# Kernel tuning notes

Measured on AMD Instinct MI355X. Metric: run time of the kernel, lower is better.

## Reference

```python
"""One hybrid decoder layer with parallel head groups (Hymba-style integration).

Inputs:
  x : (BATCH, SEQ, D_MODEL) residual stream
  c : (BATCH, D_MODEL) per-sequence conditioning vector (speaker / style / task)
Output:
  (BATCH, SEQ, D_MODEL) updated residual stream

Layer = macaron half-step SwiGLU FFN -> parallel hybrid token mixer
        (stick-breaking attention heads || Conformer convolution channel groups)
        -> macaron half-step SwiGLU FFN.
Every sub-layer: sandwich RMSNorm (pre and post) with adaLN shift/scale/gate from c.
"""
import jax, jax.numpy as jnp
from jax import lax

D_MODEL = 1024
BATCH = 4
SEQ = 8192
DEPTH = 1

ATTN_WIDTH = D_MODEL // 2
HEAD_DIM = 64
N_HEADS = ATTN_WIDTH // HEAD_DIM
CONV_WIDTH_CH = D_MODEL - ATTN_WIDTH
CONV_KERNEL = 31
D_FF = 2816
Q_BLOCK = 128
N_SUBLAYERS = 3
MIX_IN = 3 * ATTN_WIDTH + 2 * CONV_WIDTH_CH
RMS_EPS = 1e-6
LN_EPS = 1e-5


def rms_norm(x, g, eps=RMS_EPS):
    xf = x.astype(jnp.float32)
    y = xf * lax.rsqrt(jnp.mean(xf * xf, axis=-1, keepdims=True) + eps)
    return (y * g.astype(jnp.float32)).astype(x.dtype)


def layer_norm(x, g, b, eps=LN_EPS):
    xf = x.astype(jnp.float32)
    mu = jnp.mean(xf, axis=-1, keepdims=True)
    var = jnp.mean(jnp.square(xf - mu), axis=-1, keepdims=True)
    y = (xf - mu) * lax.rsqrt(var + eps)
    return (y * g.astype(jnp.float32) + b.astype(jnp.float32)).astype(x.dtype)


def modulate(h, shift, scale):
    return h * (1.0 + scale[:, None, :]) + shift[:, None, :]


def swiglu_ffn(h, w_in, w_out):
    gate, up = jnp.split(h @ w_in, 2, axis=-1)
    return (jax.nn.silu(gate) * up) @ w_out


def stick_breaking_attention(q, k, v):
    """q,k,v: (B,H,S,Dh). Strictly causal stick-breaking attention, no softmax, no positions.
    A[t,s] = sigmoid(z_ts) * prod_{s<j<t} (1 - sigmoid(z_tj)), z = q.k/sqrt(d), s < t.
    """
    seq = q.shape[2]
    scale = HEAD_DIM ** -0.5
    qf = q.astype(jnp.float32) * scale
    kf = k.astype(jnp.float32)
    vf = v.astype(jnp.float32)
    outs = []
    for start in range(0, seq, Q_BLOCK):
        end = start + Q_BLOCK
        q_blk = qf[:, :, start:end]
        k_ctx = kf[:, :, :end]
        v_ctx = vf[:, :, :end]
        z = jnp.einsum('bhqd,bhkd->bhqk', q_blk, k_ctx)
        q_pos = jnp.arange(start, end)[:, None]
        k_pos = jnp.arange(end)[None, :]
        strict = k_pos < q_pos
        log_one_minus = jnp.where(strict, jax.nn.log_sigmoid(-z), 0.0)
        after = lax.cumsum(log_one_minus, axis=3, reverse=True) - log_one_minus
        log_w = jax.nn.log_sigmoid(z) + after
        w = jnp.where(strict, jnp.exp(log_w), 0.0)
        outs.append(jnp.einsum('bhqk,bhkd->bhqd', w, v_ctx))
    return jnp.concatenate(outs, axis=2).astype(q.dtype)


def causal_depthwise_conv(u, w, b):
    y = lax.conv_general_dilated(
        u, w[:, None, :].astype(u.dtype), window_strides=(1,),
        padding=[(CONV_KERNEL - 1, 0)],
        dimension_numbers=('NWC', 'WIO', 'NWC'),
        feature_group_count=u.shape[-1])
    return y + b


def hybrid_mixer(h, w_in_mix, g_attn_out, conv_w, conv_b, conv_ln_g, conv_ln_b, w_out_mix):
    bsz, seq, _ = h.shape
    proj = h @ w_in_mix
    q, k, v, cv, cg = jnp.split(
        proj, [ATTN_WIDTH, 2 * ATTN_WIDTH, 3 * ATTN_WIDTH, 3 * ATTN_WIDTH + CONV_WIDTH_CH], axis=-1)

    def heads(t):
        return t.reshape(bsz, seq, N_HEADS, HEAD_DIM).transpose(0, 2, 1, 3)

    a = stick_breaking_attention(heads(q), heads(k), heads(v))
    a = rms_norm(a, g_attn_out[:, None, :])
    a = a.transpose(0, 2, 1, 3).reshape(bsz, seq, ATTN_WIDTH)

    u = cv * jax.nn.sigmoid(cg)
    u = causal_depthwise_conv(u, conv_w, conv_b)
    u = jax.nn.silu(layer_norm(u, conv_ln_g, conv_ln_b))

    return jnp.concatenate([a, u], axis=-1) @ w_out_mix


def sandwich_sublayer(x, g_pre, g_post, shift, scale, gate, res_w, fn):
    h = modulate(rms_norm(x, g_pre), shift, scale)
    y = rms_norm(fn(h), g_post)
    return x + res_w * (1.0 + gate[:, None, :]) * y


def setup_inputs(seed: int = 0) -> dict:
    key = jax.random.key(seed)
    ks = jax.random.split(key, 24)
    f32 = jnp.float32

    def nrm(k, shape, s):
        return jax.random.normal(k, shape, f32) * s

    def gain(k, n):
        return 1.0 + 0.02 * jax.random.normal(k, (n,), f32)

    return {
        "x": jax.random.normal(ks[0], (BATCH, SEQ, D_MODEL), f32),
        "c": jax.random.normal(ks[1], (BATCH, D_MODEL), f32),
        "w_ada": nrm(ks[2], (D_MODEL, 3 * N_SUBLAYERS * D_MODEL), 0.1 * D_MODEL ** -0.5),
        "b_ada": nrm(ks[3], (3 * N_SUBLAYERS * D_MODEL,), 0.02),
        "g_pre_ff1": gain(ks[4], D_MODEL),
        "g_post_ff1": gain(ks[5], D_MODEL),
        "ff1_w_in": nrm(ks[6], (D_MODEL, 2 * D_FF), D_MODEL ** -0.5),
        "ff1_w_out": nrm(ks[7], (D_FF, D_MODEL), D_FF ** -0.5),
        "g_pre_mix": gain(ks[8], D_MODEL),
        "g_post_mix": gain(ks[9], D_MODEL),
        "w_in_mix": nrm(ks[10], (D_MODEL, MIX_IN), D_MODEL ** -0.5),
        "g_attn_out": 1.0 + 0.02 * jax.random.normal(ks[11], (N_HEADS, HEAD_DIM), f32),
        "conv_w": nrm(ks[12], (CONV_KERNEL, CONV_WIDTH_CH), CONV_KERNEL ** -0.5),
        "conv_b": nrm(ks[13], (CONV_WIDTH_CH,), 0.02),
        "conv_ln_g": gain(ks[14], CONV_WIDTH_CH),
        "conv_ln_b": nrm(ks[15], (CONV_WIDTH_CH,), 0.02),
        "w_out_mix": nrm(ks[16], (D_MODEL, D_MODEL), D_MODEL ** -0.5),
        "g_pre_ff2": gain(ks[17], D_MODEL),
        "g_post_ff2": gain(ks[18], D_MODEL),
        "ff2_w_in": nrm(ks[19], (D_MODEL, 2 * D_FF), D_MODEL ** -0.5),
        "ff2_w_out": nrm(ks[20], (D_FF, D_MODEL), D_FF ** -0.5),
    }


def reference(x, c, w_ada, b_ada, g_pre_ff1, g_post_ff1, ff1_w_in, ff1_w_out,
              g_pre_mix, g_post_mix, w_in_mix, g_attn_out, conv_w, conv_b,
              conv_ln_g, conv_ln_b, w_out_mix, g_pre_ff2, g_post_ff2,
              ff2_w_in, ff2_w_out):
    mod = (jax.nn.silu(c) @ w_ada + b_ada).reshape(c.shape[0], N_SUBLAYERS, 3, D_MODEL)
    h = x
    for _layer in range(DEPTH):
        h = sandwich_sublayer(
            h, g_pre_ff1, g_post_ff1, mod[:, 0, 0], mod[:, 0, 1], mod[:, 0, 2], 0.5,
            lambda t: swiglu_ffn(t, ff1_w_in, ff1_w_out))
        h = sandwich_sublayer(
            h, g_pre_mix, g_post_mix, mod[:, 1, 0], mod[:, 1, 1], mod[:, 1, 2], 1.0,
            lambda t: hybrid_mixer(t, w_in_mix, g_attn_out, conv_w, conv_b,
                                   conv_ln_g, conv_ln_b, w_out_mix))
        h = sandwich_sublayer(
            h, g_pre_ff2, g_post_ff2, mod[:, 2, 0], mod[:, 2, 1], mod[:, 2, 2], 0.5,
            lambda t: swiglu_ffn(t, ff2_w_in, ff2_w_out))
    return h
```

## Files before the change

### kernel.hip

```cpp
#include <hip/hip_runtime.h>
#include <hip/hip_cooperative_groups.h>
#include <cstdio>
#include <cstdint>
namespace cg = cooperative_groups;
namespace pg8 {
#define PG8_LAS __attribute__((address_space(3)))
typedef unsigned short bf16_t;
typedef short bf16x8 __attribute__((ext_vector_type(8)));
typedef float f32x4 __attribute__((ext_vector_type(4)));
typedef unsigned u32x4 __attribute__((ext_vector_type(4)));
constexpr int BM = 256, BK = 64, HALF = 128, HTB = HALF * BK * 2  , STAGE_BYTES = 8 * HTB, NXCD = 8, WGM = 8;

__host__ __device__ __forceinline__ int lds_byte(int r, int c) { const int st = (r >> 4) * 2 + (c >> 5), rr = r & 15, cc = c & 31, ob = rr * 64 + cc * 2; return st * 1024 + (ob ^ (((ob >> 9) & 1) << 5)); }
__host__ __device__ __forceinline__ void stage_rc(int b, int& R, int& C) { const int st = b / 1024, sb = b % 1024, swz = sb ^ (((sb >> 9) & 1) << 5); R = (st >> 1) * 16 + swz / 64; C = (st & 1) * 32 + (swz % 64) / 2; }
__host__ __device__ __forceinline__ int perm32(int rho) { const int n = rho >> 4, i = rho & 15; return 8 * (i >> 2) + 4 * n + (i & 3); }

struct Unit { int pm, pn; };
struct Gemm { const bf16_t* A; const bf16_t* Bt; int M, N, K; };

struct StaticOrder {
    int nM, nN, nwg, G, c;
    __host__ __device__ void init(int M, int N, int G_, int c_) { nM = M / BM; nN = N / BM; nwg = nM * nN; G = G_; c = c_; }
    __host__ __device__ bool next(int i, Unit& u) const {
        const long L = (long)i * G + c; if (L >= nwg) return false;
        int wgid = (int)L; { const int q = nwg / NXCD, r = nwg % NXCD, xcd = wgid % NXCD, off = wgid / NXCD; wgid = (xcd < r ? xcd * (q + 1) : r * (q + 1) + (xcd - r) * q) + off; }
        const int nig = WGM * nN, gid = wgid / nig, fm = gid * WGM, gsz = (nM - fm) < WGM ? (nM - fm) : WGM;
        u.pm = fm + ((wgid % nig) % gsz); u.pn = (wgid % nig) / gsz; return true;
    }
    __device__ __forceinline__ void a_ready(const Unit&) const {}
    __device__ __forceinline__ void done(const Unit&) const {}
};

__device__ __forceinline__ unsigned cvt_pk_bf16(float lo, float hi) { unsigned r; asm volatile("v_cvt_pk_bf16_f32 %0, %1, %2" : "=v"(r) : "v"(lo), "v"(hi)); return r; }
typedef float f32x2 __attribute__((ext_vector_type(2)));
__device__ __forceinline__ float fast_sigmoid(float v) { return __builtin_amdgcn_rcpf(1.0f + __builtin_amdgcn_exp2f(-1.4426950408889634f * v)); }
struct EpiPlain {
    static constexpr bool PERM = true, AFTER_DRAIN = false;
    bf16_t* O; int ldc; float scale;
    __device__ __forceinline__ void operator()(const f32x4 (&acc)[2][2][4][2], const Unit& u, int wr, int wc, int fr, int fq) const {
        const int row0 = u.pm * BM + wr * 64 + fr, col0 = u.pn * BM + wc * 32 + 8 * fq;
#pragma unroll
        for (int ai = 0; ai < 2; ++ai)
#pragma unroll
            for (int m = 0; m < 4; ++m) { bf16_t* rowp = O + (size_t)(row0 + ai * HALF + m * 16) * ldc + col0;
#pragma unroll
                for (int bj = 0; bj < 2; ++bj) { const f32x4 v0 = acc[ai][bj][m][0] * scale, v1 = acc[ai][bj][m][1] * scale;
                    u32x4 w; w.x = cvt_pk_bf16(v0[0], v0[1]); w.y = cvt_pk_bf16(v0[2], v0[3]); w.z = cvt_pk_bf16(v1[0], v1[1]); w.w = cvt_pk_bf16(v1[2], v1[3]);
                    *(u32x4*)(rowp + bj * HALF) = w; } }
    }
};
struct EpiSwiGLU {
    static constexpr bool PERM = true, AFTER_DRAIN = false;
    bf16_t* O; int ldc;
    __device__ __forceinline__ void operator()(const f32x4 (&acc)[2][2][4][2], const Unit& u, int wr, int wc, int fr, int fq) const {
        const int row0 = u.pm * BM + wr * 64 + fr, col0 = u.pn * HALF + wc * 32 + 8 * fq;
#pragma unroll
        for (int ai = 0; ai < 2; ++ai)
#pragma unroll
            for (int m = 0; m < 4; ++m) { bf16_t* rowp = O + (size_t)(row0 + ai * HALF + m * 16) * ldc + col0;
                f32x4 r[2];
#pragma unroll
                for (int n = 0; n < 2; ++n) { const f32x4 g = acc[ai][0][m][n], up = acc[ai][1][m][n];
#pragma unroll
                    for (int e = 0; e < 4; ++e) r[n][e] = g[e] * fast_sigmoid(g[e]) * up[e]; }
                u32x4 w; w.x = cvt_pk_bf16(r[0][0], r[0][1]); w.y = cvt_pk_bf16(r[0][2], r[0][3]); w.z = cvt_pk_bf16(r[1][0], r[1][1]); w.w = cvt_pk_bf16(r[1][2], r[1][3]);
                *(u32x4*)rowp = w; }
    }
};
struct EpiMix {
    static constexpr bool PERM = true, AFTER_DRAIN = false;
    bf16_t *Q, *Kb, *U;
    __device__ __forceinline__ void operator()(const f32x4 (&acc)[2][2][4][2], const Unit& u, int wr, int wc, int fr, int fq) const {
        const int row0 = u.pm * BM + wr * 64 + fr;
        if (u.pn < 4) {
            bf16_t* base = (u.pn < 2) ? Q : Kb; const float sc = (u.pn < 2) ? 0.125f : 1.0f; const int col0 = (u.pn & 1) * BM + wc * 32 + 8 * fq;
#pragma unroll
            for (int ai = 0; ai < 2; ++ai)
#pragma unroll
                for (int m = 0; m < 4; ++m) { bf16_t* rowp = base + (size_t)(row0 + ai * HALF + m * 16) * 512 + col0;
#pragma unroll
                    for (int bj = 0; bj < 2; ++bj) { const f32x4 v0 = acc[ai][bj][m][0] * sc, v1 = acc[ai][bj][m][1] * sc;
                        u32x4 w; w.x = cvt_pk_bf16(v0[0], v0[1]); w.y = cvt_pk_bf16(v0[2], v0[3]); w.z = cvt_pk_bf16(v1[0], v1[1]); w.w = cvt_pk_bf16(v1[2], v1[3]);
                        *(u32x4*)(rowp + bj * HALF) = w; } }
        } else {
            const int col0 = (u.pn - 4) * HALF + wc * 32 + 8 * fq;
#pragma unroll
            for (int ai = 0; ai < 2; ++ai)
// ... 184 lines not shown
    } else if (mat == 1 || mat == 5) {
        const int nblk = D / 32, kb = r / nblk, nb = r % nblk, n0 = 32 * nb;
        bf16* dst = (bf16*)(ws + (mat == 1 ? WS_W1OUT : WS_W2OUT)) + (size_t)n0 * DFF;
        tr_item(in[mat == 1 ? 7 : 20], DFF, D, dst, scr, 64 * kb, n0, lane);
    } else if (mat == 2) {
        const int nblk = 2560 / 32, kb = r / nblk, nb = r % nblk, n0 = 32 * nb;
        bf16* dst;
        if (n0 < 1024) dst = (bf16*)(ws + WS_WMIXA) + (size_t)n0 * D;
        else if (n0 < 1536) dst = (bf16*)(ws + WS_WMIXV) + (size_t)(n0 - 1024) * D;
        else { const int c = n0 - 1536, bj = c / 512, cc = c % 512; dst = (bf16*)(ws + WS_WMIXA) + (size_t)(1024 + 256 * (cc / 128) + 128 * bj + (cc % 128)) * D; }
        tr_item(in[10], D, 2560, dst, scr, 64 * kb, n0, lane);
    } else {
        const int nblk = D / 32, kb = r / nblk, nb = r % nblk, n0 = 32 * nb;
        bf16* dst = (bf16*)(ws + WS_WMO) + (size_t)n0 * D;
        tr_item(in[16], D, D, dst, scr, 64 * kb, n0, lane);
    }
}
__device__ __forceinline__ void ada_item(int r, const float* __restrict__ cvec, const float* __restrict__ w_ada, float* part, int lane) {
    const int cgp = r / KCH, kc = r % KCH, n = 64 * cgp + lane;
    float sc[4], acc[4];
#pragma unroll
    for (int b = 0; b < 4; ++b) { const float v = cvec[b * D + 64 * kc + lane]; sc[b] = v / (1.0f + __expf(-v)); acc[b] = 0.f; }
    const float* wp = w_ada + (size_t)(64 * kc) * NMOD + n;
#pragma unroll
    for (int kk = 0; kk < 64; ++kk) { const float w = wp[(size_t)kk * NMOD];
#pragma unroll
        for (int b = 0; b < 4; ++b) acc[b] += rdlane(sc[b], kk) * w; }
#pragma unroll
    for (int b = 0; b < 4; ++b) part[(size_t)(kc * 4 + b) * NMOD + n] = acc[b];
}
__device__ __forceinline__ void p0_prologue(const float* const* in, unsigned char* ws, LAS unsigned char* lds, int wave, int lane) {
    LAS float* scr = (LAS float*)(lds + wave * 16384);
    const int gw = blockIdx.x * NWAVES + wave, NGW = gridDim.x * NWAVES;
    constexpr int I_IN = (D / 64) * (2 * DFF / 32), I_OUT = (DFF / 64) * (D / 32), I_MIX = (D / 64) * (2560 / 32), I_MO = (D / 64) * (D / 32);
    constexpr int NTR = 2 * I_IN + 2 * I_OUT + I_MIX + I_MO, NADA = (NMOD / 64) * KCH;
    for (int it = gw; it < NTR + NADA; it += NGW) {
        int r = it;
        if (r < I_IN) { tr_matrix(0, r, in, ws, scr, lane); continue; } r -= I_IN;
        if (r < I_OUT) { tr_matrix(1, r, in, ws, scr, lane); continue; } r -= I_OUT;
        if (r < I_MIX) { tr_matrix(2, r, in, ws, scr, lane); continue; } r -= I_MIX;
        if (r < I_MO) { tr_matrix(3, r, in, ws, scr, lane); continue; } r -= I_MO;
        if (r < I_IN) { tr_matrix(4, r, in, ws, scr, lane); continue; } r -= I_IN;
        if (r < I_OUT) { tr_matrix(5, r, in, ws, scr, lane); continue; } r -= I_OUT;
#ifndef NO_ADA
        ada_item(r, in[1], in[2], (float*)(ws + WS_PART), lane);
#endif
    }
}

template <bool HAS_Y, bool HAS_H>
__device__ __forceinline__ void norm_pass(const float* xin, const bf16* y, float* xout, bf16* h, const float* gate, const float* gpost, float rw,
                                          const float* gpre, const float* scale, const float* shift, int rowbeg, int wave, int lane) {
    f32x4 A[4], B[4], C[4];
#pragma unroll
    for (int j = 0; j < 4; ++j) { const int c = 4 * lane + 256 * j;
        if (HAS_Y) { const f32x4 g = *(const f32x4*)(gate + c), gp = *(const f32x4*)(gpost + c); A[j] = (g + 1.0f) * gp * rw; }
        if (HAS_H) { const f32x4 s = *(const f32x4*)(scale + c), gp = *(const f32x4*)(gpre + c); B[j] = (s + 1.0f) * gp; C[j] = *(const f32x4*)(shift + c); } }
    for (int i = 0; i < 16; ++i) {
        const size_t row = (size_t)(rowbeg + wave * 16 + i);
        f32x4 x[4]; u32x2 yv[4];
#pragma unroll
        for (int j = 0; j < 4; ++j) x[j] = *(const f32x4*)(xin + row * D + 4 * lane + 256 * j);
        if (HAS_Y) {
#pragma unroll
            for (int j = 0; j < 4; ++j) yv[j] = *(const u32x2*)(y + row * D + 4 * lane + 256 * j);
            f32x4 yf[4]; float ss = 0.f;
#pragma unroll
            for (int j = 0; j < 4; ++j) { yf[j] = (f32x4){bf_lo(yv[j].x), bf_hi(yv[j].x), bf_lo(yv[j].y), bf_hi(yv[j].y)}; ss += (yf[j].x * yf[j].x + yf[j].y * yf[j].y) + (yf[j].z * yf[j].z + yf[j].w * yf[j].w); }
            const float r = 1.0f / sqrtf(wave_sum(ss) * (1.0f / D) + RMS_EPS);
#pragma unroll
            for (int j = 0; j < 4; ++j) { x[j] = x[j] + A[j] * yf[j] * r; *(f32x4*)(xout + row * D + 4 * lane + 256 * j) = x[j]; }
        }
        if (HAS_H) {
            float ss = 0.f;
#pragma unroll
            for (int j = 0; j < 4; ++j) ss += (x[j].x * x[j].x + x[j].y * x[j].y) + (x[j].z * x[j].z + x[j].w * x[j].w);
            const float r = 1.0f / sqrtf(wave_sum(ss) * (1.0f / D) + RMS_EPS);
#pragma unroll
            for (int j = 0; j < 4; ++j) { const f32x4 o = x[j] * r * B[j] + C[j]; u32x2 w; w.x = pk2(o.x, o.y); w.y = pk2(o.z, o.w); *(u32x2*)(h + row * D + 4 * lane + 256 * j) = w; }
        }
    }
}

__device__ __forceinline__ void conv_group(int grp, const bf16* U, bf16* cat, const LAS float* cw, const float* conv_b, const float* ln_g, const float* ln_b, int lane) {
    const int tok0 = grp * 4, s0 = tok0 % SEQ;
    float acc[4][8], ww[4][8];
#pragma unroll
    for (int i = 0; i < 4; ++i)
#pragma unroll
        for (int e = 0; e < 8; ++e) { acc[i][e] = 0.f; ww[i][e] = 0.f; }
    const bf16* up = U + (size_t)tok0 * AW + 8 * lane;
#pragma unroll 4
    for (int j = 0; j < 36; ++j) {
#pragma unroll
        for (int e = 0; e < 8; ++e) { ww[3][e] = ww[2][e]; ww[2][e] = ww[1][e]; ww[1][e] = ww[0][e]; }
        if (j < CK) { const f32x4 w0 = *(const LAS f32x4*)(cw + j * AW + 8 * lane), w1 = *(const LAS f32x4*)(cw + j * AW + 8 * lane + 4);
#pragma unroll
            for (int e = 0; e < 4; ++e) { ww[0][e] = w0[e]; ww[0][4 + e] = w1[e]; }
        } else {
#pragma unroll
            for (int e = 0; e < 8; ++e) ww[0][e] = 0.f; }
        float xr[8];
        if (s0 - 30 + j >= 0 && j < 34) { const u32x4 v = *(const u32x4*)(up + (ptrdiff_t)(j - 30) * AW);
            xr[0] = bf_lo(v.x); xr[1] = bf_hi(v.x); xr[2] = bf_lo(v.y); xr[3] = bf_hi(v.y); xr[4] = bf_lo(v.z); xr[5] = bf_hi(v.z); xr[6] = bf_lo(v.w); xr[7] = bf_hi(v.w);
        } else {
#pragma unroll
            for (int e = 0; e < 8; ++e) xr[e] = 0.f; }
#pragma unroll
        for (int i = 0; i < 4; ++i)
#pragma unroll
            for (int e = 0; e < 8; ++e) acc[i][e] += ww[i][e] * xr[e];
    }
    const f32x4 b0 = *(const f32x4*)(conv_b + 8 * lane), b1 = *(const f32x4*)(conv_b + 8 * lane + 4);
    const f32x4 g0 = *(const f32x4*)(ln_g + 8 * lane), g1 = *(const f32x4*)(ln_g + 8 * lane + 4);
    const f32x4 lb0 = *(const f32x4*)(ln_b + 8 * lane), lb1 = *(const f32x4*)(ln_b + 8 * lane + 4);
#pragma unroll
    for (int i = 0; i < 4; ++i) {
        float v[8]; float s = 0.f;
#pragma unroll
        for (int e = 0; e < 8; ++e) { v[e] = acc[i][e] + (e < 4 ? b0[e] : b1[e - 4]); s += v[e]; }
        const float mean = wave_sum(s) * (1.0f / AW); float q = 0.f;
#pragma unroll
        for (int e = 0; e < 8; ++e) { v[e] -= mean; q += v[e] * v[e]; }
        const float rstd = 1.0f / sqrtf(wave_sum(q) * (1.0f / AW) + LN_EPS);
        float o[8];
#pragma unroll
        for (int e = 0; e < 8; ++e) { const float t = v[e] * rstd * (e < 4 ? g0[e] : g1[e - 4]) + (e < 4 ? lb0[e] : lb1[e - 4]); o[e] = t * pg8::fast_sigmoid(t); }
        u32x4 w; w.x = pk2(o[0], o[1]); w.y = pk2(o[2], o[3]); w.z = pk2(o[4], o[5]); w.w = pk2(o[6], o[7]);
        *(u32x4*)(cat + (size_t)(tok0 + i) * D + AW + 8 * lane) = w;
    }
}

__device__ __forceinline__ int crow(int r, int hi) { return (r & 3) + 8 * (r >> 2) + 4 * hi; }
__device__ __forceinline__ void attn_unit(const bf16* __restrict__ Q, const bf16* __restrict__ K, const bf16* __restrict__ VT, bf16* cat, const float* __restrict__ g_attn, int b, int h, int qb, int lane) {
    const int r32 = lane & 31, hi = lane >> 5;
    const size_t rowbase = (size_t)b * SEQ;
    const int t0 = qb * 32;
    bf16x8 qf[4];
    { const bf16* qp = Q + (rowbase + t0 + r32) * AW + h * HD + 8 * hi;
#pragma unroll
      for (int d0 = 0; d0 < 4; ++d0) qf[d0] = *(const bf16x8*)(qp + 16 * d0); }
    f32x16 o0, o1;
#pragma unroll
    for (int r = 0; r < 16; ++r) { o0[r] = 0.f; o1[r] = 0.f; }
    float carry = 0.f;
    for (int kb = qb; kb >= 0; --kb) {
        const int s0 = kb * 32;
        const bf16* kp = K + (rowbase + s0 + r32) * AW + h * HD + 8 * hi;
        bf16x8 kf[4];
#pragma unroll
        for (int d0 = 0; d0 < 4; ++d0) kf[d0] = *(const bf16x8*)(kp + 16 * d0);
        const bf16* vp = VT + (size_t)(h * HD + r32) * M + rowbase + s0 + 4 * hi;
        s16x4 va[2][2][2];
#pragma unroll
        for (int db = 0; db < 2; ++db)
#pragma unroll
            for (int ks = 0; ks < 2; ++ks) { va[db][ks][0] = *(const s16x4*)(vp + (size_t)db * 32 * M + 16 * ks); va[db][ks][1] = *(const s16x4*)(vp + (size_t)db * 32 * M + 16 * ks + 8); }
        f32x16 p;
#pragma unroll
        for (int r = 0; r < 16; ++r) p[r] = 0.f;
#pragma unroll
        for (int d0 = 0; d0 < 4; ++d0) p = __builtin_amdgcn_mfma_f32_32x32x16_bf16(kf[d0], qf[d0], p, 0, 0, 0);
        const bool diag = (kb == qb);
        float L[16];
#pragma unroll
        for (int r = 0; r < 16; ++r) { const float z = p[r];
            const float sp = fmaxf(z, 0.f) + 0.6931471805599453f * __builtin_amdgcn_logf(1.0f + __builtin_amdgcn_exp2f(-1.4426950408889634f * fabsf(z)));
            const bool valid = !diag || (crow(r, hi) < r32);
            L[r] = valid ? -sp : 0.f; }
        float E[4], O[4];
#pragma unroll
        for (int c = 0; c < 4; ++c) { const float gs = (L[4 * c] + L[4 * c + 1]) + (L[4 * c + 2] + L[4 * c + 3]);
            auto rr = __builtin_amdgcn_permlane32_swap(__float_as_uint(gs), __float_as_uint(gs), false, false);
            E[c] = __uint_as_float(rr[0]); O[c] = __uint_as_float(rr[1]); }
        float T[4]; T[3] = 0.f; T[2] = E[3] + O[3]; T[1] = T[2] + (E[2] + O[2]); T[0] = T[1] + (E[1] + O[1]);
        const float total = T[0] + (E[0] + O[0]);
        float w[16];
#pragma unroll
        for (int c = 0; c < 4; ++c) {
            const float after = carry + T[c] + (hi == 0 ? O[c] : 0.f);
            const float s3 = L[4 * c + 3] + after, s2 = L[4 * c + 2] + s3, s1 = L[4 * c + 1] + s2, s0_ = L[4 * c] + s1;
            const float ss[4] = {s0_, s1, s2, s3};
#pragma unroll
            for (int i = 0; i < 4; ++i) { const int r = 4 * c + i; const bool valid = !diag || (crow(r, hi) < r32);
                const float e = __builtin_amdgcn_exp2f(1.4426950408889634f * (p[r] + ss[i]));
                w[r] = valid ? e : 0.f; }
        }
        carry += total;
#pragma unroll
        for (int ks = 0; ks < 2; ++ks) {
            u32x4 pw; pw.x = pk2(w[8 * ks], w[8 * ks + 1]); pw.y = pk2(w[8 * ks + 2], w[8 * ks + 3]); pw.z = pk2(w[8 * ks + 4], w[8 * ks + 5]); pw.w = pk2(w[8 * ks + 6], w[8 * ks + 7]);
            const bf16x8 pb = __builtin_bit_cast(bf16x8, pw);
            const bf16x8 a0 = __builtin_shufflevector(va[0][ks][0], va[0][ks][1], 0, 1, 2, 3, 4, 5, 6, 7);
            const bf16x8 a1 = __builtin_shufflevector(va[1][ks][0], va[1][ks][1], 0, 1, 2, 3, 4, 5, 6, 7);
            o0 = __builtin_amdgcn_mfma_f32_32x32x16_bf16(a0, pb, o0, 0, 0, 0);
            o1 = __builtin_amdgcn_mfma_f32_32x32x16_bf16(a1, pb, o1, 0, 0, 0);
        }
        if (__all(carry < STICK_EXIT)) break;
    }
    float ss = 0.f;
#pragma unroll
    for (int r = 0; r < 16; ++r) ss += o0[r] * o0[r] + o1[r] * o1[r];
    { auto rr = __builtin_amdgcn_permlane32_swap(__float_as_uint(ss), __float_as_uint(ss), false, false); ss = __uint_as_float(rr[0]) + __uint_as_float(rr[1]); }
    const float rstd = 1.0f / sqrtf(ss * (1.0f / HD) + RMS_EPS);
    bf16* op = cat + (rowbase + t0 + r32) * D + h * HD + 4 * hi;
    const float* gp = g_attn + h * HD + 4 * hi;
#pragma unroll
    for (int c = 0; c < 4; ++c) {
        const f32x4 ga = *(const f32x4*)(gp + 8 * c), gb = *(const f32x4*)(gp + 32 + 8 * c);
        u32x2 wa, wb;
        wa.x = pk2(o0[4 * c] * rstd * ga.x, o0[4 * c + 1] * rstd * ga.y); wa.y = pk2(o0[4 * c + 2] * rstd * ga.z, o0[4 * c + 3] * rstd * ga.w);
        wb.x = pk2(o1[4 * c] * rstd * gb.x, o1[4 * c + 1] * rstd * gb.y); wb.y = pk2(o1[4 * c + 2] * rstd * gb.z, o1[4 * c + 3] * rstd * gb.w);
        *(u32x2*)(op + 8 * c) = wa; *(u32x2*)(op + 32 + 8 * c) = wb;
    }
}

#define XB_TMO      128
#define XB_XCNT(j)  (256  + 64 * (j))
#define XB_XSUB(j)  (1280 + 64 * (j))
#define XB_XGEN(j)  (2304 + 64 * (j))
#define XB_TOP      3328
#define XB_TOPGEN   3392
#define XCD_BAR_WORDS 3456
#define XB_SPIN_CAP (1u << 18)

__device__ __forceinline__ unsigned xb_ld(unsigned* p)              { return __hip_atomic_load(p, __ATOMIC_RELAXED, __HIP_MEMORY_SCOPE_AGENT); }
__device__ __forceinline__ unsigned xb_add(unsigned* p, unsigned v) { return __hip_atomic_fetch_add(p, v, __ATOMIC_RELAXED, __HIP_MEMORY_SCOPE_AGENT); }
__device__ __forceinline__ unsigned xb_xcc_id() { return (unsigned)__builtin_amdgcn_s_getreg((3 << 11) | 20) & 0xFu; }
#define XB_SPIN(cond, bar) do { unsigned _sp = 0; while (cond) { __builtin_amdgcn_s_sleep(1); \
    if ((++_sp & 255u) == 0u) { if (xb_ld(&(bar)[XB_TMO])) break; if (_sp > XB_SPIN_CAP) { atomicAdd(&(bar)[XB_TMO], 1u); break; } } } } while (0)

struct XcdBarrier {
    unsigned* bar; unsigned x;
    volatile LAS unsigned* st;
};

__device__ __forceinline__ XcdBarrier xcd_barrier_post(unsigned* bar, volatile LAS unsigned* st) {
    XcdBarrier b; b.bar = bar; b.x = xb_xcc_id(); b.st = st;
    if (threadIdx.x == 0) (void)xb_add(&bar[XB_XCNT(b.x)], 1u);
    return b;
}
__device__ __forceinline__ void xcd_barrier_complete(unsigned* bar, unsigned x, unsigned& nloc, unsigned& nx) {
    const unsigned G = gridDim.x * gridDim.y * gridDim.z;
    unsigned sum, cnt, mine, sp = 0u;
    for (;;) {
        sum = 0u; cnt = 0u; mine = 0u;
#pragma unroll
        for (unsigned j = 0; j < 16; ++j) { const unsigned c = xb_ld(&bar[XB_XCNT(j)]); sum += c; cnt += (c > 0u) ? 1u : 0u; mine = (j == x) ? c : mine; }
        if (sum == G) break;
        __builtin_amdgcn_s_sleep(1);
        if ((++sp & 255u) == 0u) { if (xb_ld(&bar[XB_TMO])) break; if (sp > XB_SPIN_CAP) { atomicAdd(&bar[XB_TMO], 1u); break; } }
    }
    nloc = mine > 0u ? mine : 1u; nx = cnt > 0u ? cnt : 1u;
}

__device__ __forceinline__ void xcd_barrier(const XcdBarrier& b) {
    asm volatile("s_waitcnt vmcnt(0)" ::: "memory");
    __syncthreads();
    if (threadIdx.x == 0) {
        unsigned* bar = b.bar;
        __builtin_amdgcn_s_waitcnt(0);
        unsigned nloc = b.st[0], nx = b.st[1];
        if (nloc == 0u) { xcd_barrier_complete(bar, b.x, nloc, nx); b.st[0] = nloc; b.st[1] = nx; }
        const unsigned old = xb_add(&bar[XB_XSUB(b.x)], 1u);
        const unsigned gen = old / nloc;
        if (old + 1u == (gen + 1u) * nloc) {
            __builtin_amdgcn_fence(__ATOMIC_RELEASE, "agent");
            asm volatile("s_waitcnt vmcnt(0)" ::: "memory");
            const unsigned og = xb_add(&bar[XB_TOP], 1u);
            const unsigned tg = og / nx;
            if (og + 1u == (tg + 1u) * nx) xb_add(&bar[XB_TOPGEN], 1u);
            else XB_SPIN(xb_ld(&bar[XB_TOPGEN]) == tg, bar);
            __builtin_amdgcn_fence(__ATOMIC_ACQUIRE, "agent");
            xb_add(&bar[XB_XGEN(b.x)], 1u);
            asm volatile("s_waitcnt vmcnt(0)" ::: "memory");
        } else {
            XB_SPIN(xb_ld(&bar[XB_XGEN(b.x)]) == gen, bar);
            __builtin_amdgcn_fence(__ATOMIC_ACQUIRE, "agent");
            asm volatile("s_waitcnt vmcnt(0)" ::: "memory");
        }
    }
    __syncthreads();
}

struct Args { const float* in[21]; float* out; unsigned char* ws; };
__global__ void __launch_bounds__(NTHREADS, 2) fwd_megakernel(Args args) {
    extern __shared__ __attribute__((aligned(16))) unsigned char lds_raw[];
    LAS unsigned char* lds = (LAS unsigned char*)lds_raw;
    cg::grid_group grid = cg::this_grid();
    const int tid = threadIdx.x, lane = tid & 63, wave = __builtin_amdgcn_readfirstlane(tid >> 6);
    const int G = gridDim.x, bid = blockIdx.x;
    unsigned char* ws = args.ws;
    const float* const* in = args.in;
    bf16* Hb = (bf16*)(ws + WS_H); bf16* Yb = (bf16*)(ws + WS_Y); bf16* ACT = (bf16*)(ws + WS_ACT);
    bf16* Qb = (bf16*)(ws + WS_Q); bf16* Kb = (bf16*)(ws + WS_K); bf16* VT = (bf16*)(ws + WS_VT); bf16* Ub = (bf16*)(ws + WS_U); bf16* CAT = (bf16*)(ws + WS_CAT);
    float* part = (float*)(ws + WS_PART); float* modtab = (float*)(ws + WS_MODTAB);
    for (int u = tid; u < (LDS_BYTES - 131072) / 4; u += NTHREADS) ((LAS unsigned*)(lds + 131072))[u] = 0u;
    __syncthreads();
    XcdBarrier bar = xcd_barrier_post((unsigned*)(ws + WS_CTL), (volatile LAS unsigned*)(lds + 131072 + 64));
    const int rowbeg = bid * (M / 256), batch = rowbeg / SEQ;
#define GRID_BAR() xcd_barrier(bar)
#define FRESH_LANE() ({ int l_ = lane; asm volatile("" : "+v"(l_)); l_; })
#define MODV(sub, j) (modtab + ((size_t)batch * 9 + (sub) * 3 + (j)) * D)

    p0_prologue(in, ws, lds, wave, FRESH_LANE());
    grid.sync();

    {
        if (tid < 36) { const int f4 = bid * 36 + tid;
            const int bb = f4 / (NMOD / 4), off = (f4 % (NMOD / 4)) * 4;
            f32x4 s = *(const f32x4*)(in[3] + off);
#pragma unroll
            for (int kc = 0; kc < KCH; ++kc) s = s + *(const f32x4*)(part + (size_t)(kc * 4 + bb) * NMOD + off);
            *(f32x4*)(modtab + (size_t)bb * NMOD + off) = s; }
        LAS float* ml = (LAS float*)lds;
        { const int off = tid * 4; f32x4 s = *(const f32x4*)(in[3] + off);
#pragma unroll
          for (int kc = 0; kc < KCH; ++kc) s = s + *(const f32x4*)(part + (size_t)(kc * 4 + batch) * NMOD + off);
          *(LAS f32x4*)(ml + off) = s; }
        __syncthreads();
        norm_pass<false, true>(in[0], nullptr, nullptr, Hb, nullptr, nullptr, 0.f, in[4], (const float*)(ml + D), (const float*)ml, rowbeg, wave, FRESH_LANE());
    }
    GRID_BAR();

    { pg8::Gemm g{Hb, (const bf16*)(ws + WS_W1IN), M, 2 * DFF, D}; pg8::StaticOrder S; S.init(M, 2 * DFF, G, bid);
      pg8::EpiSwiGLU E{ACT, DFF};
      pg8::gemm_phase<pg8::EpiSwiGLU, pg8::StaticOrder, true, true>(lds, g, S, E); }
    GRID_BAR();
    { pg8::Gemm g{ACT, (const bf16*)(ws + WS_W1OUT), M, D, DFF}; pg8::StaticOrder S; S.init(M, D, G, bid);
      pg8::EpiPlain E{Yb, D, 1.0f};
      pg8::gemm_phase<pg8::EpiPlain, pg8::StaticOrder, true, true>(lds, g, S, E); }
    GRID_BAR();
    norm_pass<true, true>(in[0], Yb, args.out, Hb, MODV(0, 2), in[5], 0.5f, in[8], MODV(1, 1), MODV(1, 0), rowbeg, wave, FRESH_LANE());
    GRID_BAR();
    { pg8::Gemm g{Hb, (const bf16*)(ws + WS_WMIXA), M, 2048, D}; pg8::StaticOrder S; S.init(M, 2048, G, bid);
      pg8::EpiMix E{Qb, Kb, Ub};
      pg8::gemm_phase<pg8::EpiMix, pg8::StaticOrder, true, true>(lds, g, S, E); }
    { pg8::Gemm g{(const bf16*)(ws + WS_WMIXV), Hb, AW, M, D}; pg8::StaticOrder S; S.init(AW, M, G, bid);
      pg8::EpiPlain E{VT, M, 1.0f};
      pg8::gemm_phase<pg8::EpiPlain, pg8::StaticOrder, true, true>(lds, g, S, E); }
    GRID_BAR();
    {
        LAS float* cw = (LAS float*)lds;
        for (int i = tid; i < CK * AW / 4; i += NTHREADS) *(LAS f32x4*)(cw + 4 * i) = *(const f32x4*)(in[12] + 4 * i);
        __syncthreads();
        const int gw = bid * NWAVES + wave, NGW = G * NWAVES; const int lane6 = FRESH_LANE();
#ifndef NO_CONV
        for (int grp = gw; grp < M / 4; grp += NGW) conv_group(grp, Ub, CAT, cw, in[13], in[14], in[15], lane6);
#endif
        for (int v = bid; v < BATCH * NHEAD * 8; v += G) { const int bh = v >> 3, qb0 = 32 * (v & 7);
#ifndef NO_ATTN
            for (int j = 0; j < 4; ++j) attn_unit(Qb, Kb, VT, CAT, in[11], bh / NHEAD, bh % NHEAD, qb0 + 8 * j + wave, lane6);
#endif
        }
    }
    GRID_BAR();
    { pg8::Gemm g{CAT, (const bf16*)(ws + WS_WMO), M, D, D}; pg8::StaticOrder S; S.init(M, D, G, bid);
      pg8::EpiPlain E{Yb, D, 1.0f};
      pg8::gemm_phase<pg8::EpiPlain, pg8::StaticOrder, true, true>(lds, g, S, E); }
    GRID_BAR();
    norm_pass<true, true>(args.out, Yb, args.out, Hb, MODV(1, 2), in[9], 1.0f, in[17], MODV(2, 1), MODV(2, 0), rowbeg, wave, FRESH_LANE());
    GRID_BAR();
    { pg8::Gemm g{Hb, (const bf16*)(ws + WS_W2IN), M, 2 * DFF, D}; pg8::StaticOrder S; S.init(M, 2 * DFF, G, bid);
      pg8::EpiSwiGLU E{ACT, DFF};
      pg8::gemm_phase<pg8::EpiSwiGLU, pg8::StaticOrder, true, true>(lds, g, S, E); }
    GRID_BAR();
    { pg8::Gemm g{ACT, (const bf16*)(ws + WS_W2OUT), M, D, DFF}; pg8::StaticOrder S; S.init(M, D, G, bid);
      pg8::EpiPlain E{Yb, D, 1.0f};
      pg8::gemm_phase<pg8::EpiPlain, pg8::StaticOrder, true, true>(lds, g, S, E); }
    GRID_BAR();
    norm_pass<true, false>(args.out, Yb, args.out, nullptr, MODV(2, 2), in[18], 0.5f, nullptr, nullptr, nullptr, rowbeg, wave, FRESH_LANE());
}

extern "C" void kernel_launch(void* const* d_in, const int* in_sizes, int n_in, void* d_out, int out_size, void* d_ws, size_t ws_size, hipStream_t stream) {
    static int grid = 0;
    if (grid == 0) {
        if (n_in != 21 || in_sizes[0] != M * D || out_size != M * D || ws_size < WS_END) { fprintf(stderr, "kernel_launch: unexpected problem geometry (n_in %d, ws %zu)\n", n_in, ws_size); grid = -1; return; }
        int dev = 0, cus = 0, per_cu = 0;
        hipGetDevice(&dev); hipDeviceGetAttribute(&cus, hipDeviceAttributeMultiprocessorCount, dev);
        if (hipFuncSetAttribute((const void*)fwd_megakernel, hipFuncAttributeMaxDynamicSharedMemorySize, LDS_BYTES) != hipSuccess) { fprintf(stderr, "kernel_launch: hipFuncSetAttribute failed\n"); grid = -1; return; }
        hipOccupancyMaxActiveBlocksPerMultiprocessor(&per_cu, (const void*)fwd_megakernel, NTHREADS, LDS_BYTES);
        (void)hipGetLastError();
        if (per_cu < 1 || cus != 256) fprintf(stderr, "kernel_launch: note: occupancy %d blocks/CU, %d CUs\n", per_cu, cus);
        grid = 256;
    }
    if (grid < 0) return;
    if (hipMemsetAsync((char*)d_ws + WS_CTL, 0, 16384, stream) != hipSuccess) { fprintf(stderr, "kernel_launch: memset failed\n"); return; }
    Args a{};
    for (int i = 0; i < 21; ++i) a.in[i] = (const float*)d_in[i];
    a.out = (float*)d_out; a.ws = (unsigned char*)d_ws;
    void* kargs[] = {&a};
    hipError_t e = hipLaunchCooperativeKernel((const void*)fwd_megakernel, dim3(grid), dim3(NTHREADS), kargs, LDS_BYTES, stream);
    if (e != hipSuccess) fprintf(stderr, "kernel_launch: cooperative launch failed: %s\n", hipGetErrorString(e));
}
```

Measured before the change: 1.581 ms.

## Double-buffer attention K/V loads and interleave conv with attention per wave

Attention's K/V fragment loads are double-buffered so the next key block is fetched while the current tile is computed, with the diagonal tile specialized at compile time. The conv loop is rewritten with packed f32x2 accumulators and register rotation instead of shifting weight arrays. The mixer phase now assigns each block a fixed head/query-block slice and alternates attention and conv steps across half the waves to balance MFMA and VALU work. The new schedule hardcodes the grid size assumption (bid maps directly to bh and qb), and it adds REP_* macros for repeated-phase timing, which default to 1.

```diff
diff --git a/kernel.hip b/kernel.hip
--- a/kernel.hip
+++ b/kernel.hip
@@ -3,6 +3,24 @@
 #include <cstdio>
 #include <cstdint>
 namespace cg = cooperative_groups;
+#ifndef REP_ATTN
+#define REP_ATTN 1
+#endif
+#ifndef REP_CONV
+#define REP_CONV 1
+#endif
+#ifndef REP_P2
+#define REP_P2 1
+#endif
+#ifndef REP_P4
+#define REP_P4 1
+#endif
+#ifndef REP_P0
+#define REP_P0 1
+#endif
+#ifndef REP_P3
+#define REP_P3 1
+#endif
 namespace pg8 {
 #define PG8_LAS __attribute__((address_space(3)))
 typedef unsigned short bf16_t;
@@ -353,35 +371,27 @@
     }
 }
 
+typedef float f32x2 __attribute__((ext_vector_type(2)));
 __device__ __forceinline__ void conv_group(int grp, const bf16* U, bf16* cat, const LAS float* cw, const float* conv_b, const float* ln_g, const float* ln_b, int lane) {
     const int tok0 = grp * 4, s0 = tok0 % SEQ;
-    float acc[4][8], ww[4][8];
-#pragma unroll
-    for (int i = 0; i < 4; ++i)
-#pragma unroll
-        for (int e = 0; e < 8; ++e) { acc[i][e] = 0.f; ww[i][e] = 0.f; }
+    f32x2 acc[4][4], w0[4], w1[4], w2[4], w3[4];
+#pragma unroll
+    for (int e = 0; e < 4; ++e) { w0[e] = (f32x2){0.f, 0.f}; w1[e] = w0[e]; w2[e] = w0[e]; w3[e] = w0[e];
+#pragma unroll
+        for (int i = 0; i < 4; ++i) acc[i][e] = (f32x2){0.f, 0.f}; }
     const bf16* up = U + (size_t)tok0 * AW + 8 * lane;
-#pragma unroll 4
-    for (int j = 0; j < 36; ++j) {
-#pragma unroll
-        for (int e = 0; e < 8; ++e) { ww[3][e] = ww[2][e]; ww[2][e] = ww[1][e]; ww[1][e] = ww[0][e]; }
-        if (j < CK) { const f32x4 w0 = *(const LAS f32x4*)(cw + j * AW + 8 * lane), w1 = *(const LAS f32x4*)(cw + j * AW + 8 * lane + 4);
-#pragma unroll
-            for (int e = 0; e < 4; ++e) { ww[0][e] = w0[e]; ww[0][4 + e] = w1[e]; }
-        } else {
-#pragma unroll
-            for (int e = 0; e < 8; ++e) ww[0][e] = 0.f; }
-        float xr[8];
-        if (s0 - 30 + j >= 0 && j < 34) { const u32x4 v = *(const u32x4*)(up + (ptrdiff_t)(j - 30) * AW);
-            xr[0] = bf_lo(v.x); xr[1] = bf_hi(v.x); xr[2] = bf_lo(v.y); xr[3] = bf_hi(v.y); xr[4] = bf_lo(v.z); xr[5] = bf_hi(v.z); xr[6] = bf_lo(v.w); xr[7] = bf_hi(v.w);
-        } else {
-#pragma unroll
-            for (int e = 0; e < 8; ++e) xr[e] = 0.f; }
-#pragma unroll
-        for (int i = 0; i < 4; ++i)
-#pragma unroll
-            for (int e = 0; e < 8; ++e) acc[i][e] += ww[i][e] * xr[e];
-    }
+    const LAS float* cwl = cw + 8 * lane;
+#define CONV_STEP(j, WA, WB, WC, WD) do { const int j_ = (j); \
+        if (j_ < CK) { const f32x4 a_ = *(const LAS f32x4*)(cwl + j_ * AW), b_ = *(const LAS f32x4*)(cwl + j_ * AW + 4); \
+            WA[0] = (f32x2){a_[0], a_[1]}; WA[1] = (f32x2){a_[2], a_[3]}; WA[2] = (f32x2){b_[0], b_[1]}; WA[3] = (f32x2){b_[2], b_[3]}; } \
+        else { WA[0] = (f32x2){0.f, 0.f}; WA[1] = WA[0]; WA[2] = WA[0]; WA[3] = WA[0]; } \
+        u32x4 v_ = (u32x4){0u, 0u, 0u, 0u}; \
+        if (s0 - 30 + j_ >= 0 && j_ < 34) v_ = *(const u32x4*)(up + (ptrdiff_t)(j_ - 30) * AW); \
+        const f32x2 x_[4] = {(f32x2){bf_lo(v_.x), bf_hi(v_.x)}, (f32x2){bf_lo(v_.y), bf_hi(v_.y)}, (f32x2){bf_lo(v_.z), bf_hi(v_.z)}, (f32x2){bf_lo(v_.w), bf_hi(v_.w)}}; \
+        _Pragma("unroll") for (int e = 0; e < 4; ++e) { acc[0][e] += WA[e] * x_[e]; acc[1][e] += WB[e] * x_[e]; acc[2][e] += WC[e] * x_[e]; acc[3][e] += WD[e] * x_[e]; } } while (0)
+#pragma unroll 1
+    for (int j4 = 0; j4 < 36; j4 += 4) { CONV_STEP(j4, w0, w1, w2, w3); CONV_STEP(j4 + 1, w3, w0, w1, w2); CONV_STEP(j4 + 2, w2, w3, w0, w1); CONV_STEP(j4 + 3, w1, w2, w3, w0); }
+#undef CONV_STEP
     const f32x4 b0 = *(const f32x4*)(conv_b + 8 * lane), b1 = *(const f32x4*)(conv_b + 8 * lane + 4);
     const f32x4 g0 = *(const f32x4*)(ln_g + 8 * lane), g1 = *(const f32x4*)(ln_g + 8 * lane + 4);
     const f32x4 lb0 = *(const f32x4*)(ln_b + 8 * lane), lb1 = *(const f32x4*)(ln_b + 8 * lane + 4);
@@ -389,7 +399,7 @@
     for (int i = 0; i < 4; ++i) {
         float v[8]; float s = 0.f;
 #pragma unroll
-        for (int e = 0; e < 8; ++e) { v[e] = acc[i][e] + (e < 4 ? b0[e] : b1[e - 4]); s += v[e]; }
+        for (int e = 0; e < 8; ++e) { v[e] = acc[i][e >> 1][e & 1] + (e < 4 ? b0[e] : b1[e - 4]); s += v[e]; }
         const float mean = wave_sum(s) * (1.0f / AW); float q = 0.f;
 #pragma unroll
         for (int e = 0; e < 8; ++e) { v[e] -= mean; q += v[e] * v[e]; }
@@ -403,10 +413,64 @@
 }
 
 __device__ __forceinline__ int crow(int r, int hi) { return (r & 3) + 8 * (r >> 2) + 4 * hi; }
+struct KVFrag { bf16x8 kf[4]; s16x4 va[2][2][2]; };
+__device__ __forceinline__ void kv_load(KVFrag& f, const bf16* __restrict__ kp, const bf16* __restrict__ vp) {
+#pragma unroll
+    for (int d0 = 0; d0 < 4; ++d0) f.kf[d0] = *(const bf16x8*)(kp + 16 * d0);
+#pragma unroll
+    for (int db = 0; db < 2; ++db)
+#pragma unroll
+        for (int ks = 0; ks < 2; ++ks) { f.va[db][ks][0] = *(const s16x4*)(vp + (size_t)db * 32 * M + 16 * ks); f.va[db][ks][1] = *(const s16x4*)(vp + (size_t)db * 32 * M + 16 * ks + 8); }
+}
+template <bool DIAG>
+__device__ __forceinline__ void attn_tile(const KVFrag& f, const bf16x8 (&qf)[4], f32x16& o0, f32x16& o1, float& carry, int r32, int hi) {
+    f32x16 p;
+#pragma unroll
+    for (int r = 0; r < 16; ++r) p[r] = 0.f;
+#pragma unroll
+    for (int d0 = 0; d0 < 4; ++d0) p = __builtin_amdgcn_mfma_f32_32x32x16_bf16(f.kf[d0], qf[d0], p, 0, 0, 0);
+    float L[16];
+#pragma unroll
+    for (int r = 0; r < 16; ++r) { const float z = p[r];
+        const float sp = fmaxf(z, 0.f) + 0.6931471805599453f * __builtin_amdgcn_logf(1.0f + __builtin_amdgcn_exp2f(-1.4426950408889634f * fabsf(z)));
+        L[r] = (!DIAG || (crow(r, hi) < r32)) ? -sp : 0.f; }
+    float E[4], O[4];
+#pragma unroll
+    for (int c = 0; c < 4; ++c) { const float gs = (L[4 * c] + L[4 * c + 1]) + (L[4 * c + 2] + L[4 * c + 3]);
+        auto rr = __builtin_amdgcn_permlane32_swap(__float_as_uint(gs), __float_as_uint(gs), false, false);
+        E[c] = __uint_as_float(rr[0]); O[c] = __uint_as_float(rr[1]); }
+    float T[4]; T[3] = 0.f; T[2] = E[3] + O[3]; T[1] = T[2] + (E[2] + O[2]); T[0] = T[1] + (E[1] + O[1]);
+    const float total = T[0] + (E[0] + O[0]);
+    float w[16];
+#pragma unroll
+    for (int c = 0; c < 4; ++c) {
+        const float after = carry + T[c] + (hi == 0 ? O[c] : 0.f);
+        const float s3 = L[4 * c + 3] + after, s2 = L[4 * c + 2] + s3, s1 = L[4 * c + 1] + s2, s0_ = L[4 * c] + s1;
+        const float ss[4] = {s0_, s1, s2, s3};
+#pragma unroll
+        for (int i = 0; i < 4; ++i) { const int r = 4 * c + i;
+            const float e = __builtin_amdgcn_exp2f(1.4426950408889634f * (p[r] + ss[i]));
+            w[r] = (!DIAG || (crow(r, hi) < r32)) ? e : 0.f; }
+    }
+    carry += total;
+#pragma unroll
+    for (int ks = 0; ks < 2; ++ks) {
+        u32x4 pw; pw.x = pk2(w[8 * ks], w[8 * ks + 1]); pw.y = pk2(w[8 * ks + 2], w[8 * ks + 3]); pw.z = pk2(w[8 * ks + 4], w[8 * ks + 5]); pw.w = pk2(w[8 * ks + 6], w[8 * ks + 7]);
+        const bf16x8 pb = __builtin_bit_cast(bf16x8, pw);
+        const bf16x8 a0 = __builtin_shufflevector(f.va[0][ks][0], f.va[0][ks][1], 0, 1, 2, 3, 4, 5, 6, 7);
+        const bf16x8 a1 = __builtin_shufflevector(f.va[1][ks][0], f.va[1][ks][1], 0, 1, 2, 3, 4, 5, 6, 7);
+        o0 = __builtin_amdgcn_mfma_f32_32x32x16_bf16(a0, pb, o0, 0, 0, 0);
+        o1 = __builtin_amdgcn_mfma_f32_32x32x16_bf16(a1, pb, o1, 0, 0, 0);
+    }
+}
 __device__ __forceinline__ void attn_unit(const bf16* __restrict__ Q, const bf16* __restrict__ K, const bf16* __restrict__ VT, bf16* cat, const float* __restrict__ g_attn, int b, int h, int qb, int lane) {
     const int r32 = lane & 31, hi = lane >> 5;
     const size_t rowbase = (size_t)b * SEQ;
     const int t0 = qb * 32;
+    const bf16* kp = K + (rowbase + t0 + r32) * AW + h * HD + 8 * hi;
+    const bf16* vp = VT + (size_t)(h * HD + r32) * M + rowbase + t0 + 4 * hi;
+    KVFrag fa, fb;
+    kv_load(fa, kp, vp);
     bf16x8 qf[4];
     { const bf16* qp = Q + (rowbase + t0 + r32) * AW + h * HD + 8 * hi;
 #pragma unroll
@@ -415,59 +479,17 @@
 #pragma unroll
     for (int r = 0; r < 16; ++r) { o0[r] = 0.f; o1[r] = 0.f; }
     float carry = 0.f;
-    for (int kb = qb; kb >= 0; --kb) {
-        const int s0 = kb * 32;
-        const bf16* kp = K + (rowbase + s0 + r32) * AW + h * HD + 8 * hi;
-        bf16x8 kf[4];
-#pragma unroll
-        for (int d0 = 0; d0 < 4; ++d0) kf[d0] = *(const bf16x8*)(kp + 16 * d0);
-        const bf16* vp = VT + (size_t)(h * HD + r32) * M + rowbase + s0 + 4 * hi;
-        s16x4 va[2][2][2];
-#pragma unroll
-        for (int db = 0; db < 2; ++db)
-#pragma unroll
-            for (int ks = 0; ks < 2; ++ks) { va[db][ks][0] = *(const s16x4*)(vp + (size_t)db * 32 * M + 16 * ks); va[db][ks][1] = *(const s16x4*)(vp + (size_t)db * 32 * M + 16 * ks + 8); }
-        f32x16 p;
-#pragma unroll
-        for (int r = 0; r < 16; ++r) p[r] = 0.f;
-#pragma unroll
-        for (int d0 = 0; d0 < 4; ++d0) p = __builtin_amdgcn_mfma_f32_32x32x16_bf16(kf[d0], qf[d0], p, 0, 0, 0);
-        const bool diag = (kb == qb);
-        float L[16];
-#pragma unroll
-        for (int r = 0; r < 16; ++r) { const float z = p[r];
-            const float sp = fmaxf(z, 0.f) + 0.6931471805599453f * __builtin_amdgcn_logf(1.0f + __builtin_amdgcn_exp2f(-1.4426950408889634f * fabsf(z)));
-            const bool valid = !diag || (crow(r, hi) < r32);
-            L[r] = valid ? -sp : 0.f; }
-        float E[4], O[4];
-#pragma unroll
-        for (int c = 0; c < 4; ++c) { const float gs = (L[4 * c] + L[4 * c + 1]) + (L[4 * c + 2] + L[4 * c + 3]);
-            auto rr = __builtin_amdgcn_permlane32_swap(__float_as_uint(gs), __float_as_uint(gs), false, false);
-            E[c] = __uint_as_float(rr[0]); O[c] = __uint_as_float(rr[1]); }
-        float T[4]; T[3] = 0.f; T[2] = E[3] + O[3]; T[1] = T[2] + (E[2] + O[2]); T[0] = T[1] + (E[1] + O[1]);
-        const float total = T[0] + (E[0] + O[0]);
-        float w[16];
-#pragma unroll
-        for (int c = 0; c < 4; ++c) {
-            const float after = carry + T[c] + (hi == 0 ? O[c] : 0.f);
-            const float s3 = L[4 * c + 3] + after, s2 = L[4 * c + 2] + s3, s1 = L[4 * c + 1] + s2, s0_ = L[4 * c] + s1;
-            const float ss[4] = {s0_, s1, s2, s3};
-#pragma unroll
-            for (int i = 0; i < 4; ++i) { const int r = 4 * c + i; const bool valid = !diag || (crow(r, hi) < r32);
-                const float e = __builtin_amdgcn_exp2f(1.4426950408889634f * (p[r] + ss[i]));
-                w[r] = valid ? e : 0.f; }
-        }
-        carry += total;
-#pragma unroll
-        for (int ks = 0; ks < 2; ++ks) {
-            u32x4 pw; pw.x = pk2(w[8 * ks], w[8 * ks + 1]); pw.y = pk2(w[8 * ks + 2], w[8 * ks + 3]); pw.z = pk2(w[8 * ks + 4], w[8 * ks + 5]); pw.w = pk2(w[8 * ks + 6], w[8 * ks + 7]);
-            const bf16x8 pb = __builtin_bit_cast(bf16x8, pw);
-            const bf16x8 a0 = __builtin_shufflevector(va[0][ks][0], va[0][ks][1], 0, 1, 2, 3, 4, 5, 6, 7);
-            const bf16x8 a1 = __builtin_shufflevector(va[1][ks][0], va[1][ks][1], 0, 1, 2, 3, 4, 5, 6, 7);
-            o0 = __builtin_amdgcn_mfma_f32_32x32x16_bf16(a0, pb, o0, 0, 0, 0);
-            o1 = __builtin_amdgcn_mfma_f32_32x32x16_bf16(a1, pb, o1, 0, 0, 0);
-        }
-        if (__all(carry < STICK_EXIT)) break;
+    int kb = qb;
+    { const int nb = kb > 0 ? 1 : 0; kv_load(fb, kp - (ptrdiff_t)nb * 32 * AW, vp - nb * 32); }
+    attn_tile<true>(fa, qf, o0, o1, carry, r32, hi);
+    while (kb > 0 && !__all(carry < STICK_EXIT)) {
+        --kb;
+        { const int nb = kb > 0 ? kb - 1 : 0; const ptrdiff_t back = (ptrdiff_t)(qb - nb) * 32; kv_load(fa, kp - back * AW, vp - back); }
+        attn_tile<false>(fb, qf, o0, o1, carry, r32, hi);
+        if (kb == 0 || __all(carry < STICK_EXIT)) break;
+        --kb;
+        { const int nb = kb > 0 ? kb - 1 : 0; const ptrdiff_t back = (ptrdiff_t)(qb - nb) * 32; kv_load(fb, kp - back * AW, vp - back); }
+        attn_tile<false>(fa, qf, o0, o1, carry, r32, hi);
     }
     float ss = 0.f;
 #pragma unroll
@@ -574,6 +596,7 @@
 #define FRESH_LANE() ({ int l_ = lane; asm volatile("" : "+v"(l_)); l_; })
 #define MODV(sub, j) (modtab + ((size_t)batch * 9 + (sub) * 3 + (j)) * D)
 
+    for (int rep = 0; rep < REP_P0; ++rep)
     p0_prologue(in, ws, lds, wave, FRESH_LANE());
     grid.sync();
 
@@ -594,14 +617,17 @@
     }
     GRID_BAR();
 
+    for (int rep = 0; rep < REP_P2; ++rep)
     { pg8::Gemm g{Hb, (const bf16*)(ws + WS_W1IN), M, 2 * DFF, D}; pg8::StaticOrder S; S.init(M, 2 * DFF, G, bid);
       pg8::EpiSwiGLU E{ACT, DFF};
       pg8::gemm_phase<pg8::EpiSwiGLU, pg8::StaticOrder, true, true>(lds, g, S, E); }
     GRID_BAR();
+    for (int rep = 0; rep < REP_P3; ++rep)
     { pg8::Gemm g{ACT, (const bf16*)(ws + WS_W1OUT), M, D, DFF}; pg8::StaticOrder S; S.init(M, D, G, bid);
       pg8::EpiPlain E{Yb, D, 1.0f};
       pg8::gemm_phase<pg8::EpiPlain, pg8::StaticOrder, true, true>(lds, g, S, E); }
     GRID_BAR();
+    for (int rep = 0; rep < REP_P4; ++rep)
     norm_pass<true, true>(in[0], Yb, args.out, Hb, MODV(0, 2), in[5], 0.5f, in[8], MODV(1, 1), MODV(1, 0), rowbeg, wave, FRESH_LANE());
     GRID_BAR();
     { pg8::Gemm g{Hb, (const bf16*)(ws + WS_WMIXA), M, 2048, D}; pg8::StaticOrder S; S.init(M, 2048, G, bid);
@@ -616,13 +642,12 @@
         for (int i = tid; i < CK * AW / 4; i += NTHREADS) *(LAS f32x4*)(cw + 4 * i) = *(const f32x4*)(in[12] + 4 * i);
         __syncthreads();
         const int gw = bid * NWAVES + wave, NGW = G * NWAVES; const int lane6 = FRESH_LANE();
-#ifndef NO_CONV
-        for (int grp = gw; grp < M / 4; grp += NGW) conv_group(grp, Ub, CAT, cw, in[13], in[14], in[15], lane6);
-#endif
-        for (int v = bid; v < BATCH * NHEAD * 8; v += G) { const int bh = v >> 3, qb0 = 32 * (v & 7);
-#ifndef NO_ATTN
-            for (int j = 0; j < 4; ++j) attn_unit(Qb, Kb, VT, CAT, in[11], bh / NHEAD, bh % NHEAD, qb0 + 8 * j + wave, lane6);
-#endif
+        const int bh = bid >> 3, qb0 = 32 * (bid & 7);
+        for (int rep = 0; rep < REP_ATTN; ++rep)
+        for (int st = 0; st < 8; ++st) {
+            const int j = st >> 1; const bool do_attn = ((st & 1) == 0) == (wave < 4);
+            if (do_attn) attn_unit(Qb, Kb, VT, CAT, in[11], bh / NHEAD, bh % NHEAD, qb0 + 8 * j + wave, lane6);
+            else conv_group(gw + j * NGW, Ub, CAT, cw, in[13], in[14], in[15], lane6);
         }
     }
     GRID_BAR();
```

Result: faster. 1.549 ms (-2.0%).
